# Performance work log

Hardware: AMD Instinct MI355X
Metric: run time of the kernel (lower is better)

Reference implementation:

```python
import math
import jax, jax.numpy as jnp
from jax import lax

D_MODEL = 1024
BATCH = 4
SEQ = 8192
DEPTH = 2

MLA_HEADS = 8
MLA_NOPE = 64
MLA_ROPE = 32
MLA_QK = MLA_NOPE + MLA_ROPE
MLA_V = 64
MLA_Q_RANK = 384
MLA_KV_RANK = 256
ROPE_BASE = 10000.0
Q_BLOCK = 128

GLA_HEADS = 4
GLA_DK = 64
GLA_DV = 128
GLA_GATE_RANK = 16
GLA_TAU = 16.0
GLA_CHUNK = 64

S5_CH = 512
S5_GROUP = 16
S5_GROUPS = S5_CH // S5_GROUP
S5_STATE = 64
S5_DT_MIN = 0.001
S5_DT_MAX = 0.1

N_BRANCH = 3
BRANCH_W = 512
D_FF = 4 * D_MODEL
EPS = 1e-6

IN_SIZES = (MLA_Q_RANK, MLA_KV_RANK, MLA_ROPE,
            GLA_HEADS * GLA_DK, GLA_HEADS * GLA_DK, GLA_HEADS * GLA_DV, GLA_GATE_RANK, GLA_HEADS * GLA_DV,
            S5_CH,
            N_BRANCH * D_MODEL)
D_IN = sum(IN_SIZES)


def rms_norm(x, g):
    xf = x.astype(jnp.float32)
    y = xf * lax.rsqrt(jnp.mean(xf * xf, axis=-1, keepdims=True) + EPS)
    return (y * g.astype(jnp.float32)).astype(x.dtype)


def rope(x, cos, sin):
    x1, x2 = jnp.split(x, 2, axis=-1)
    return jnp.concatenate([x1 * cos - x2 * sin, x1 * sin + x2 * cos], axis=-1)


def split_in(z):
    idx = []
    acc = 0
    for s in IN_SIZES[:-1]:
        acc += s
        idx.append(acc)
    return jnp.split(z, idx, axis=-1)


def mla_mixer(h_cq, h_ckv, k_pe, q_norm_g, w_uq, kv_norm_g, w_ukv, q_head_g, k_head_g, cos, sin):
    B, L, _ = h_cq.shape
    dt = h_cq.dtype
    q = (rms_norm(h_cq, q_norm_g) @ w_uq).reshape(B, L, MLA_HEADS, MLA_QK)
    kv = (rms_norm(h_ckv, kv_norm_g) @ w_ukv).reshape(B, L, MLA_HEADS, MLA_NOPE + MLA_V)
    k_nope, v = kv[..., :MLA_NOPE], kv[..., MLA_NOPE:]
    k = jnp.concatenate([k_nope, jnp.broadcast_to(k_pe[:, :, None, :], (B, L, MLA_HEADS, MLA_ROPE))], axis=-1)
    q = rms_norm(q, q_head_g)
    k = rms_norm(k, k_head_g)
    c4, s4 = cos[:, None, :].astype(dt), sin[:, None, :].astype(dt)
    q = jnp.concatenate([q[..., :MLA_NOPE], rope(q[..., MLA_NOPE:], c4, s4)], axis=-1)
    k = jnp.concatenate([k[..., :MLA_NOPE], rope(k[..., MLA_NOPE:], c4, s4)], axis=-1)
    q = q.transpose(0, 2, 1, 3)
    k = k.transpose(0, 2, 1, 3)
    v = v.transpose(0, 2, 1, 3)
    n_blk = L // Q_BLOCK
    qb = q.reshape(B, MLA_HEADS, n_blk, Q_BLOCK, MLA_QK).transpose(2, 0, 1, 3, 4)
    key_pos = jnp.arange(L)
    scale = MLA_QK ** -0.5

    def attend(args):
        qi, blk = args
        s = jnp.einsum('bhqd,bhkd->bhqk', qi, k).astype(jnp.float32) * scale
        q_pos = blk * Q_BLOCK + jnp.arange(Q_BLOCK)
        mask = key_pos[None, :] <= q_pos[:, None]
        s = jnp.where(mask, s, jnp.finfo(jnp.float32).min)
        p = jax.nn.softmax(s, axis=-1)
        return jnp.einsum('bhqk,bhkd->bhqd', p.astype(v.dtype), v)

    o = lax.map(attend, (qb, jnp.arange(n_blk)))
    return o.transpose(1, 0, 3, 2, 4).reshape(B, L, MLA_HEADS * MLA_V)


def gla_mixer(q, k, v, g_lr, r, w_gate, b_gate, out_g):
    B, L, _ = q.shape
    dt = q.dtype
    n_ch = L // GLA_CHUNK
    f32 = jnp.float32

    def chunks(t, d):
        return t.astype(f32).reshape(B, n_ch, GLA_CHUNK, GLA_HEADS, d).transpose(0, 3, 1, 2, 4)

    log_a = jax.nn.log_sigmoid(g_lr.astype(f32) @ w_gate.astype(f32) + b_gate.astype(f32)) / GLA_TAU
    qc = chunks(q, GLA_DK) * (GLA_DK ** -0.5)
    kc = chunks(k, GLA_DK)
    vc = chunks(v, GLA_DV)
    bc = jnp.cumsum(chunks(log_a, GLA_DK), axis=3)
    b_last = bc[..., -1:, :]
    q_t = qc * jnp.exp(bc)
    k_t = kc * jnp.exp(-bc)
    k_end = kc * jnp.exp(b_last - bc)
    causal = jnp.tril(jnp.ones((GLA_CHUNK, GLA_CHUNK), dtype=bool))
    a_intra = jnp.where(causal, jnp.einsum('bhncd,bhnsd->bhncs', q_t, k_t), 0.0)
    o_intra = jnp.einsum('bhncs,bhnse->bhnce', a_intra, vc)
    d_state = jnp.einsum('bhncd,bhnce->bhnde', k_end, vc)
    decay = jnp.exp(b_last[..., 0, :])

    def step(S, inp):
        dS_n, dec_n = inp
        return dec_n[..., None] * S + dS_n, S

    S0 = jnp.zeros((B, GLA_HEADS, GLA_DK, GLA_DV), f32)
    _, S_prev = lax.scan(step, S0, (jnp.moveaxis(d_state, 2, 0), jnp.moveaxis(decay, 2, 0)))
    S_prev = jnp.moveaxis(S_prev, 0, 2)
    o = o_intra + jnp.einsum('bhncd,bhnde->bhnce', q_t, S_prev)
    o = o.transpose(0, 2, 3, 1, 4).reshape(B, L, GLA_HEADS, GLA_DV)
    o = rms_norm(o, out_g) * jax.nn.silu(r.astype(f32)).reshape(B, L, GLA_HEADS, GLA_DV)
    return o.reshape(B, L, GLA_HEADS * GLA_DV).astype(dt)


def diag_combine(e1, e2):
    a1, b1 = e1
    a2, b2 = e2
    return a1 * a2, a2 * b1 + b2


def s5_mixer(u, lam_re, lam_im, b_re, b_im, c_re, c_im, d, log_dt, w_glu, b_glu):
    B, L, _ = u.shape
    f32 = jnp.float32
    uf = u.astype(f32).reshape(B, L, S5_GROUPS, S5_GROUP)
    lam = lax.complex(jnp.minimum(lam_re.astype(f32), -1e-4), lam_im.astype(f32))
    step = jnp.exp(log_dt.astype(f32))[:, None]
    lam_bar = jnp.exp(lam * step)
    b_bar = ((lam_bar - 1.0) / lam)[..., None] * lax.complex(b_re.astype(f32), b_im.astype(f32))
    bu = lax.complex(jnp.einsum('blgi,gpi->blgp', uf, jnp.real(b_bar)),
                     jnp.einsum('blgi,gpi->blgp', uf, jnp.imag(b_bar)))
    a = jnp.broadcast_to(lam_bar, bu.shape)
    _, states = lax.associative_scan(diag_combine, (a, bu), axis=1)
    y = (jnp.einsum('blgp,gip->blgi', jnp.real(states), c_re.astype(f32))
         - jnp.einsum('blgp,gip->blgi', jnp.imag(states), c_im.astype(f32))
         + d.astype(f32) * uf)
    y = jax.nn.gelu(y.reshape(B, L, S5_CH))
    y = y * jax.nn.sigmoid(y @ w_glu.astype(f32) + b_glu.astype(f32))
    return y.astype(u.dtype)


def setup_inputs(seed: int = 0) -> dict:
    key = jax.random.key(seed)
    ks = iter(jax.random.split(key, 40))
    f32 = jnp.float32

    def nrm(shape, scale):
        return jax.random.normal(next(ks), shape, f32) * scale

    def gain(shape):
        return 1.0 + 0.02 * jax.random.normal(next(ks), shape, f32)

    n_idx = jnp.arange(S5_STATE, dtype=f32)
    return {
        'x': nrm((BATCH, SEQ, D_MODEL), 1.0),
        'norm1_g': gain((DEPTH, D_MODEL)),
        'w_in': nrm((DEPTH, D_MODEL, D_IN), D_MODEL ** -0.5),
        'mla_q_norm_g': gain((DEPTH, MLA_Q_RANK)),
        'mla_w_uq': nrm((DEPTH, MLA_Q_RANK, MLA_HEADS * MLA_QK), MLA_Q_RANK ** -0.5),
        'mla_kv_norm_g': gain((DEPTH, MLA_KV_RANK)),
        'mla_w_ukv': nrm((DEPTH, MLA_KV_RANK, MLA_HEADS * (MLA_NOPE + MLA_V)), MLA_KV_RANK ** -0.5),
        'mla_q_head_g': gain((DEPTH, MLA_QK)),
        'mla_k_head_g': gain((DEPTH, MLA_QK)),
        'gla_w_gate': nrm((DEPTH, GLA_GATE_RANK, GLA_HEADS * GLA_DK), GLA_GATE_RANK ** -0.5),
        'gla_b_gate': nrm((DEPTH, GLA_HEADS * GLA_DK), 0.1),
        'gla_out_g': gain((DEPTH, GLA_DV)),
        's5_lam_re': -0.5 + nrm((DEPTH, S5_GROUPS, S5_STATE), 0.01),
        's5_lam_im': jnp.pi * n_idx + nrm((DEPTH, S5_GROUPS, S5_STATE), 0.01),
        's5_b_re': nrm((DEPTH, S5_GROUPS, S5_STATE, S5_GROUP), (2 * S5_GROUP) ** -0.5),
        's5_b_im': nrm((DEPTH, S5_GROUPS, S5_STATE, S5_GROUP), (2 * S5_GROUP) ** -0.5),
        's5_c_re': nrm((DEPTH, S5_GROUPS, S5_GROUP, S5_STATE), S5_STATE ** -0.5),
        's5_c_im': nrm((DEPTH, S5_GROUPS, S5_GROUP, S5_STATE), S5_STATE ** -0.5),
        's5_d': nrm((DEPTH, S5_GROUPS, S5_GROUP), 1.0),
        's5_log_dt': jax.random.uniform(next(ks), (DEPTH, S5_GROUPS), f32,
                                        minval=math.log(S5_DT_MIN), maxval=math.log(S5_DT_MAX)),
        's5_w_glu': nrm((DEPTH, S5_CH, S5_CH), S5_CH ** -0.5),
        's5_b_glu': nrm((DEPTH, S5_CH), 0.01),
        'w_br_mla': nrm((DEPTH, BRANCH_W, D_MODEL), BRANCH_W ** -0.5),
        'w_br_gla': nrm((DEPTH, BRANCH_W, D_MODEL), BRANCH_W ** -0.5),
        'w_br_s5': nrm((DEPTH, BRANCH_W, D_MODEL), BRANCH_W ** -0.5),
        'gate_b': nrm((DEPTH, N_BRANCH * D_MODEL), 0.01),
        'w_out': nrm((DEPTH, D_MODEL, D_MODEL), D_MODEL ** -0.5),
        'norm2_g': gain((DEPTH, D_MODEL)),
        'w_ff1': nrm((DEPTH, D_MODEL, D_FF), D_MODEL ** -0.5),
        'w_ff2': nrm((DEPTH, D_FF, D_MODEL), D_FF ** -0.5),
    }


def reference(x, norm1_g, w_in, mla_q_norm_g, mla_w_uq, mla_kv_norm_g, mla_w_ukv, mla_q_head_g,
              mla_k_head_g, gla_w_gate, gla_b_gate, gla_out_g, s5_lam_re, s5_lam_im, s5_b_re, s5_b_im,
              s5_c_re, s5_c_im, s5_d, s5_log_dt, s5_w_glu, s5_b_glu, w_br_mla, w_br_gla, w_br_s5, gate_b,
              w_out, norm2_g, w_ff1, w_ff2):
    B, L, D = x.shape
    pos = jnp.arange(L, dtype=jnp.float32)
    inv_freq = ROPE_BASE ** (-jnp.arange(0, MLA_ROPE, 2, dtype=jnp.float32) / MLA_ROPE)
    ang = pos[:, None] * inv_freq[None, :]
    cos, sin = jnp.cos(ang), jnp.sin(ang)
    for l in range(DEPTH):
        h = rms_norm(x, norm1_g[l])
        z = h @ w_in[l]
        (cq, ckv, kpe, gq, gk, gv, glr, gr, su, gates) = split_in(z)
        kpe = rope(kpe, cos.astype(kpe.dtype), sin.astype(kpe.dtype)) * 1.0 if False else kpe
        o_a = mla_mixer(cq, ckv, kpe, mla_q_norm_g[l], mla_w_uq[l], mla_kv_norm_g[l], mla_w_ukv[l],
                        mla_q_head_g[l], mla_k_head_g[l], cos, sin)
        o_b = gla_mixer(gq, gk, gv, glr, gr, gla_w_gate[l], gla_b_gate[l], gla_out_g[l])
        o_c = s5_mixer(su, s5_lam_re[l], s5_lam_im[l], s5_b_re[l], s5_b_im[l], s5_c_re[l], s5_c_im[l],
                       s5_d[l], s5_log_dt[l], s5_w_glu[l], s5_b_glu[l])
        g = jax.nn.sigmoid(gates + gate_b[l]).reshape(B, L, N_BRANCH, D)
        merged = (g[:, :, 0] * (o_a @ w_br_mla[l])
                  + g[:, :, 1] * (o_b @ w_br_gla[l])
                  + g[:, :, 2] * (o_c @ w_br_s5[l]))
        x = x + merged @ w_out[l]
        h2 = rms_norm(x, norm2_g[l])
        x = x + jnp.square(jax.nn.relu(h2 @ w_ff1[l])) @ w_ff2[l]
    return x
```

## Files before the change

### kernel.hip

```cpp
#include <hip/hip_runtime.h>
#include <hip/hip_cooperative_groups.h>
#include <cstdio>
#include <cstdint>
namespace cg = cooperative_groups;

#define DI __device__ __forceinline__
typedef unsigned short bf16_t;
typedef short bf16x8 __attribute__((ext_vector_type(8)));
typedef short s16x4 __attribute__((ext_vector_type(4)));
typedef float f32x4 __attribute__((ext_vector_type(4)));
typedef float f32x16 __attribute__((ext_vector_type(16)));

constexpr int T_ = 32768, L_ = 8192, D_ = 1024, DIN = 5808, DFF = 4096;
constexpr int ZLD = 2736;
constexpr int C_CQ = 0, C_CKV = 384, C_KPE = 640, C_GQ = 672, C_GK = 928, C_GV = 1184, C_GLR = 1696, C_GR = 1712, C_SU = 2224;
constexpr float EPS = 1e-6f;
constexpr int NTHR = 512;
constexpr int LDS_BYTES = 147456;
constexpr int LDS_UNIT_OFF = LDS_BYTES - 16;

constexpr size_t OFF_Z = 0;
constexpr size_t OFF_QRAW = 179306496;
constexpr size_t OFF_KVRAW = OFF_QRAW + 50331648;
constexpr size_t OFF_KPE2 = OFF_KVRAW + 67108864;
constexpr size_t OFF_EOA = OFF_KPE2 + 16777216;
constexpr size_t OFF_H = OFF_EOA + 33554432;
constexpr size_t OFF_GS = OFF_H + 67108864;
constexpr size_t OFF_UA = OFF_GS + 33554432;
constexpr size_t OFF_W = OFF_UA + 50331648;
constexpr size_t W_IN = 0, W_UQ = W_IN + (size_t)DIN * 1024, W_UKV = W_UQ + 768 * 384, W_GLU = W_UKV + 1024 * 256,
                 W_BR = W_GLU + 512 * 512, W_OUT = W_BR + 3 * 1024 * 512, W_END = W_OUT + 1024 * 1024;
constexpr size_t OFF_MATS = OFF_W + ((W_END * 2 + 255) / 256) * 256;
constexpr size_t OFF_MY = OFF_MATS + 32 * 256 * 256 * 2;
constexpr size_t OFF_ROPE = OFF_MY + 32 * 256 * 384 * 2;
constexpr size_t OFF_GDEC = OFF_ROPE + 2 * 8192 * 16 * 4;
constexpr size_t OFF_CTL = OFF_GDEC + 2048 * 64 * 4;
constexpr size_t WS_END = OFF_CTL + 4096;
constexpr size_t OFF_FFH = OFF_Z;
constexpr size_t OFF_MERGED = OFF_QRAW;
constexpr size_t OFF_SCR = OFF_GS;
constexpr size_t OFF_WFF1 = OFF_UA, OFF_WFF2 = OFF_UA + (size_t)4096 * 1024 * 2;
static_assert(WS_END <= 536870912ull, "workspace");
static_assert((size_t)T_ * 4096 * 2 <= OFF_KPE2, "ffh overlay");

struct Params { const float* in[30]; float* out; unsigned char* ws; int ph_lo, ph_hi; };

struct Ctx {
  const Params& P;
  const float* const* in; float* out; unsigned char* ws;
  int layer;
  DI const float* inp(int i, size_t per_layer) const { return P.in[i] + (size_t)layer * per_layer; }
};

DI bf16_t f2bf(float x) { unsigned u = __float_as_uint(x); u += 0x7fffu + ((u >> 16) & 1u); return (bf16_t)(u >> 16); }
DI float bf2f(bf16_t b) { return __uint_as_float(((unsigned)b) << 16); }
DI unsigned pack2(float lo, float hi) { return (unsigned)f2bf(lo) | ((unsigned)f2bf(hi) << 16); }
DI float wave_sum(float v) {
#pragma unroll
  for (int o = 32; o; o >>= 1) v += __shfl_xor(v, o);
  return v;
}
DI float sigmoidf_(float x) { return 1.f / (1.f + __expf(-x)); }
DI void store4bf(bf16_t* p, const f32x4& v) { uint2 w; w.x = pack2(v[0], v[1]); w.y = pack2(v[2], v[3]); *(uint2*)p = w; }
DI f32x4 load4bf(const bf16_t* p) { uint2 w = *(const uint2*)p; f32x4 v; v[0] = __uint_as_float(w.x << 16); v[1] = __uint_as_float(w.x & 0xffff0000u); v[2] = __uint_as_float(w.y << 16); v[3] = __uint_as_float(w.y & 0xffff0000u); return v; }

constexpr int BK = 64, HALF = 128, HT = HALF * BK;
DI int lds_byte(int r, int c) { int st = (r >> 4) * 2 + (c >> 5), rr = r & 15, cc = c & 31, ob = rr * 64 + cc * 2; return st * 1024 + (ob ^ (((ob >> 9) & 1) << 5)); }
DI void stage_rc(int b, int& R, int& C) { int st = b / 1024, sb = b % 1024, swz = sb ^ (((sb >> 9) & 1) << 5); R = (st >> 1) * 16 + swz / 64; C = (st & 1) * 32 + (swz % 64) / 2; }

#define FOR_ACC(...) \
  _Pragma("unroll") for (int ai = 0; ai < 2; ++ai) _Pragma("unroll") for (int m = 0; m < 4; ++m) { const int row = brow + ai * 128 + wr * 64 + m * 16 + fr; \
  _Pragma("unroll") for (int bj = 0; bj < 2; ++bj) _Pragma("unroll") for (int n = 0; n < 2; ++n) { const int col = bcol + bj * 128 + wc * 32 + n * 16 + fq * 4; const f32x4 v = acc[ai][bj][m][n]; __VA_ARGS__ } asm volatile("" ::: "memory"); }

template <int lda, int ldb, int K, class Epi>
DI void gemm_tile(const bf16_t* __restrict__ A, const bf16_t* __restrict__ Bt, int brow, int bcol, const Epi& epi) {
  extern __shared__ __attribute__((aligned(16))) unsigned char smem[];
  bf16_t* shm = (bf16_t*)smem;
#define SA(b, h) (shm + ((b) * 2 + (h)) * HT)
#define SB(b, h) (shm + (4 + (b) * 2 + (h)) * HT)
#define STAGE(P, BASE, LD, VO, br, kt) do { const char* _g = (const char*)((BASE) + (long)(br) * (LD) + (long)(kt) * BK); \
    for (int _i = 0; _i < 2; ++_i) { \
      __builtin_amdgcn_global_load_lds((const unsigned*)(_g + VO[_i]), (unsigned*)((char*)(P) + tidx * 16 + _i * 8192), 16, 0, 0); } } while (0)
#define LDA(dst, b, h) for (int m = 0; m < 4; ++m) for (int k = 0; k < 2; ++k) \
    dst[m][k] = *reinterpret_cast<const bf16x8*>((char*)SA(b, h) + lds_byte(wr * 64 + m * 16 + fr, k * 32 + fq * 8))
#define LDB(dst, b, h) for (int n = 0; n < 2; ++n) for (int k = 0; k < 2; ++k) \
    dst[n][k] = *reinterpret_cast<const bf16x8*>((char*)SB(b, h) + lds_byte(wc * 32 + n * 16 + fr, k * 32 + fq * 8))
#define MMA(ai, bj, At, Bf) do { __builtin_amdgcn_s_setprio(1); \
    for (int m = 0; m < 4; ++m) for (int n = 0; n < 2; ++n) for (int k = 0; k < 2; ++k) \
      acc[ai][bj][m][n] = __builtin_amdgcn_mfma_f32_16x16x32_bf16(Bf[n][k], At[m][k], acc[ai][bj][m][n], 0, 0, 0); \
    __builtin_amdgcn_s_setprio(0); } while (0)
#define WAIT_V(n) asm volatile("s_waitcnt vmcnt(" #n ")" ::: "memory")
#define WAIT_L(n) asm volatile("s_waitcnt lgkmcnt(" #n ")" ::: "memory")
#define BAR __builtin_amdgcn_s_barrier()
#define SCHED __builtin_amdgcn_sched_barrier(0)
  int tidx; asm volatile("v_mov_b32 %0, %1" : "=v"(tidx) : "v"(threadIdx.x));
  const int wid = tidx >> 6, lane = tidx & 63, wr = wid >> 2, wc = wid & 3, fr = lane & 15, fq = lane >> 4;
  f32x4 acc[2][2][4][2] = {};
  bf16x8 At[4][2], B0[2][2], B1[2][2];
  const int nt = K / BK;
  unsigned voA[2], voB[2];
  for (int i = 0; i < 2; ++i) { int r_, c_; stage_rc(tidx * 16 + i * 8192, r_, c_); voA[i] = (unsigned)(r_ * lda + c_) * 2u; voB[i] = (unsigned)(r_ * ldb + c_) * 2u; }
  asm volatile("s_waitcnt vmcnt(0) lgkmcnt(0)" ::: "memory");
  __builtin_amdgcn_s_barrier();
  STAGE(SB(0, 0), Bt, ldb, voB, bcol, 0); STAGE(SA(0, 0), A, lda, voA, brow, 0);
  STAGE(SB(0, 1), Bt, ldb, voB, bcol + HALF, 0); STAGE(SA(0, 1), A, lda, voA, brow + HALF, 0);
  if (wr == 1) BAR;
  WAIT_V(4); BAR;
  STAGE(SB(1, 0), Bt, ldb, voB, bcol, 1); STAGE(SA(1, 0), A, lda, voA, brow, 1); STAGE(SB(1, 1), Bt, ldb, voB, bcol + HALF, 1);
  WAIT_V(6); BAR;
// ... 160 lines not shown
  float* Kt = ci + 1024;
  float* dv = Kt + 4096;
  const int tid = threadIdx.x;
  bf16_t* ME = (bf16_t*)(c.ws + OFF_MATS);
  bf16_t* MY = (bf16_t*)(c.ws + OFF_MY);
  for (int g = blockIdx.x; g < 32; g += gridDim.x) {
    __syncthreads();
    if (tid < 64) {
      const int p = tid;
      const float lre = fminf(c.inp(12, 2048)[g * 64 + p], -1e-4f), lim = c.inp(13, 2048)[g * 64 + p];
      const float step = expf(c.inp(19, 32)[g]);
      for (int d = 0; d <= 16; ++d) { const float mag = expf(lre * step * d); float s, co; sincosf(lim * step * d, &s, &co); lp_re[d * 64 + p] = mag * co; lp_im[d * 64 + p] = mag * s; }
      const float nr = lp_re[64 + p] - 1.f, ni = lp_im[64 + p];
      const float den = 1.f / (lre * lre + lim * lim);
      const float kr = (nr * lre + ni * lim) * den, ki = (ni * lre - nr * lim) * den;
      for (int i = 0; i < 16; ++i) { const float br = c.inp(14, 32768)[(g * 64 + p) * 16 + i], bi = c.inp(15, 32768)[(g * 64 + p) * 16 + i]; bb_re[p * 16 + i] = kr * br - ki * bi; bb_im[p * 16 + i] = kr * bi + ki * br; }
    }
    for (int i = tid; i < 1024; i += NTHR) { cr[i] = c.inp(16, 32768)[g * 1024 + i]; ci[i] = c.inp(17, 32768)[g * 1024 + i]; }
    if (tid < 16) dv[tid] = c.inp(18, 512)[g * 16 + tid];
    __syncthreads();
    for (int idx = tid; idx < 4096; idx += NTHR) {
      const int d = idx >> 8, i = (idx >> 4) & 15, i2 = idx & 15; float s = 0.f;
      for (int p = 0; p < 64; ++p) { const float lr = lp_re[d * 64 + p], li = lp_im[d * 64 + p], br = bb_re[p * 16 + i2], bi = bb_im[p * 16 + i2];
        const float wre = lr * br - li * bi, wim = lr * bi + li * br; s += cr[i * 64 + p] * wre - ci[i * 64 + p] * wim; }
      Kt[idx] = s;
    }
    __syncthreads();
    for (int idx = tid; idx < 256 * 384; idx += NTHR) {
      const int n = idx / 384, k = idx % 384, j = n >> 4, i = n & 15; float val;
      if (k < 256) { const int j2 = k >> 4, i2 = k & 15; val = (j >= j2) ? Kt[((j - j2) * 16 + i) * 16 + i2] + ((j == j2 && i == i2) ? dv[i] : 0.f) : 0.f; }
      else if (k < 320) { const int p = k - 256; val = cr[i * 64 + p] * lp_re[(j + 1) * 64 + p] - ci[i * 64 + p] * lp_im[(j + 1) * 64 + p]; }
      else { const int p = k - 320; val = -(cr[i * 64 + p] * lp_im[(j + 1) * 64 + p] + ci[i * 64 + p] * lp_re[(j + 1) * 64 + p]); }
      MY[(size_t)g * 256 * 384 + idx] = f2bf(val);
    }
    for (int idx = tid; idx < 256 * 256; idx += NTHR) {
      const int n = idx >> 8, k = idx & 255, j2 = k >> 4, i2 = k & 15; float val = 0.f;
      if (n < 128) { const int p = n & 63; const float lr = lp_re[(15 - j2) * 64 + p], li = lp_im[(15 - j2) * 64 + p], br = bb_re[p * 16 + i2], bi = bb_im[p * 16 + i2];
        val = (n < 64) ? (lr * br - li * bi) : (lr * bi + li * br); }
      ME[(size_t)g * 65536 + idx] = f2bf(val);
    }
  }
}

DI void rope_table(const Ctx& c) {
  float* cs = (float*)(c.ws + OFF_ROPE); float* sn = cs + 8192 * 16;
  for (int idx = blockIdx.x * NTHR + threadIdx.x; idx < 8192 * 16; idx += gridDim.x * NTHR) {
    const int pos = idx >> 4, i = idx & 15;
    const float invf = powf(10000.f, -(float)(2 * i) / 32.f);
    const float ang = (float)pos * invf;
    cs[idx] = (float)cos((double)ang); sn[idx] = (float)sin((double)ang);
  }
}

DI void gla_bc(const Ctx& c, const bf16_t* Z, int t0, int h, float* glr_s, float* wg_s, float* bc_s) {
  const int tid = threadIdx.x;
  const float* wg = c.inp(9, 16 * 256); const float* bg = c.inp(10, 256);
  for (int idx = tid; idx < 1024; idx += NTHR) { const int cc = idx >> 4, r = idx & 15; glr_s[idx] = bf2f(Z[(size_t)(t0 + cc) * ZLD + C_GLR + r]); wg_s[idx] = wg[(idx >> 6) * 256 + h * 64 + (idx & 63)]; }
  __syncthreads();
  for (int idx = tid; idx < 4096; idx += NTHR) {
    const int cc = idx >> 6, d = idx & 63; float a = bg[h * 64 + d];
#pragma unroll
    for (int r = 0; r < 16; ++r) a += glr_s[cc * 16 + r] * wg_s[r * 64 + d];
    bc_s[idx] = (fminf(a, 0.f) - log1pf(expf(-fabsf(a)))) * (1.f / 16.f);
  }
  __syncthreads();
  if (tid < 64) { float run = 0.f; for (int cc = 0; cc < 64; ++cc) { run += bc_s[cc * 64 + tid]; bc_s[cc * 64 + tid] = run; } }
  __syncthreads();
}

DI void gla_pass1(const Ctx& c, int unit) {
  extern __shared__ __attribute__((aligned(16))) unsigned char smem[];
  float* glr_s = (float*)smem; float* wg_s = glr_s + 1024; float* bc_s = wg_s + 1024; float* ke_s = bc_s + 4096; float* v_s = ke_s + 4096;
  const bf16_t* Z = (const bf16_t*)(c.ws + OFF_Z);
  int tid_; asm volatile("v_mov_b32 %0, %1" : "=v"(tid_) : "v"(threadIdx.x));
  const int tid = tid_, n = unit & 127, bh = unit >> 7, h = bh & 3, b = bh >> 2, t0 = b * L_ + n * 64;
  __syncthreads();
  gla_bc(c, Z, t0, h, glr_s, wg_s, bc_s);
  for (int idx = tid; idx < 4096; idx += NTHR) { const int cc = idx >> 6, d = idx & 63; ke_s[idx] = bf2f(Z[(size_t)(t0 + cc) * ZLD + C_GK + h * 64 + d]) * __expf(bc_s[63 * 64 + d] - bc_s[idx]); }
  for (int idx = tid; idx < 8192; idx += NTHR) { const int cc = idx >> 7, e = idx & 127; v_s[idx] = bf2f(Z[(size_t)(t0 + cc) * ZLD + C_GV + h * 128 + e]); }
  __syncthreads();
  const int e = tid & 127, d0 = (tid >> 7) * 16;
  float a[16];
#pragma unroll
  for (int i = 0; i < 16; ++i) a[i] = 0.f;
  for (int cc = 0; cc < 64; ++cc) {
    const float vv = v_s[cc * 128 + e];
#pragma unroll
    for (int i = 0; i < 16; ++i) a[i] += vv * ke_s[cc * 64 + d0 + i];
  }
  bf16_t* GS = (bf16_t*)(c.ws + OFF_GS) + (size_t)unit * 8192;
#pragma unroll
  for (int i = 0; i < 16; ++i) GS[(d0 + i) * 128 + e] = f2bf(a[i]);
  if (tid < 64) ((float*)(c.ws + OFF_GDEC))[unit * 64 + tid] = __expf(bc_s[63 * 64 + tid]);
}

DI void gla_scan(const Ctx& c) {
  bf16_t* GS = (bf16_t*)(c.ws + OFF_GS); const float* dec = (const float*)(c.ws + OFF_GDEC);
  for (int idx = blockIdx.x * NTHR + threadIdx.x; idx < 16 * 8192; idx += gridDim.x * NTHR) {
    const int bh = idx >> 13, ed = idx & 8191, d = ed >> 7;
    float S = 0.f;
    bf16_t* p = GS + (size_t)bh * 128 * 8192 + ed; const float* dp = dec + bh * 128 * 64 + d;
#pragma unroll 8
    for (int n = 0; n < 128; ++n) { const float ds = bf2f(p[(size_t)n * 8192]); const float dc = dp[n * 64]; p[(size_t)n * 8192] = f2bf(S); S = dc * S + ds; }
  }
}

DI void gla_pass3(const Ctx& c, int unit) {
  extern __shared__ __attribute__((aligned(16))) unsigned char smem[];
  float* glr_s = (float*)smem; float* wg_s = glr_s + 1024; float* bc_s = wg_s + 1024;
  float* A_s = (float*)smem;
  float* qt_s = (float*)smem + 6144;
  float* kt_s = qt_s + 4160;
  float* v_s = kt_s + 4096;
  float* S_s = v_s + 8192;
  float* red_s = S_s + 8192;
  bf16_t* Z = (bf16_t*)(c.ws + OFF_Z);
  int tid_; asm volatile("v_mov_b32 %0, %1" : "=v"(tid_) : "v"(threadIdx.x));
  const int tid = tid_, n = unit & 127, bh = unit >> 7, h = bh & 3, b = bh >> 2, t0 = b * L_ + n * 64;
  __syncthreads();
  gla_bc(c, Z, t0, h, glr_s, wg_s, bc_s);
  for (int idx = tid; idx < 4096; idx += NTHR) {
    const int cc = idx >> 6, d = idx & 63; const float bcv = bc_s[idx];
    qt_s[cc * 65 + d] = bf2f(Z[(size_t)(t0 + cc) * ZLD + C_GQ + h * 64 + d]) * 0.125f * __expf(bcv);
    kt_s[idx] = bf2f(Z[(size_t)(t0 + cc) * ZLD + C_GK + h * 64 + d]) * __expf(-bcv);
  }
  const bf16_t* GS = (const bf16_t*)(c.ws + OFF_GS) + (size_t)unit * 8192;
  for (int idx = tid; idx < 8192; idx += NTHR) { const int cc = idx >> 7, e = idx & 127; v_s[idx] = bf2f(Z[(size_t)(t0 + cc) * ZLD + C_GV + h * 128 + e]); S_s[idx] = bf2f(GS[idx]); }
  __syncthreads();
  const int cc = tid & 63, wg8 = tid >> 6;
  {
    float a[8];
#pragma unroll
    for (int i = 0; i < 8; ++i) a[i] = 0.f;
    for (int d = 0; d < 64; ++d) { const float qv = qt_s[cc * 65 + d];
#pragma unroll
      for (int i = 0; i < 8; ++i) a[i] += qv * kt_s[(wg8 * 8 + i) * 64 + d]; }
#pragma unroll
    for (int i = 0; i < 8; ++i) { const int s = wg8 * 8 + i; A_s[cc * 65 + s] = (s <= cc) ? a[i] : 0.f; }
  }
  __syncthreads();
  const int e0 = wg8 * 16;
  float o[16];
#pragma unroll
  for (int i = 0; i < 16; ++i) o[i] = 0.f;
  for (int s = 0; s < 64; ++s) { const float av = A_s[cc * 65 + s];
#pragma unroll
    for (int i = 0; i < 16; ++i) o[i] += av * v_s[s * 128 + e0 + i]; }
  for (int d = 0; d < 64; ++d) { const float qv = qt_s[cc * 65 + d];
#pragma unroll
    for (int i = 0; i < 16; ++i) o[i] += qv * S_s[d * 128 + e0 + i]; }
  float ss = 0.f;
#pragma unroll
  for (int i = 0; i < 16; ++i) ss += o[i] * o[i];
  red_s[wg8 * 64 + cc] = ss;
  __syncthreads();
  float tot = 0.f;
#pragma unroll
  for (int i = 0; i < 8; ++i) tot += red_s[i * 64 + cc];
  const float rinv = rsqrtf(tot * (1.f / 128.f) + EPS);
  const float* og = c.inp(11, 128);
  const bf16_t* rp = Z + (size_t)(t0 + cc) * ZLD + C_GR + h * 128 + e0;
  bf16_t* op = Z + (size_t)(t0 + cc) * ZLD + C_GV + h * 128 + e0;
#pragma unroll
  for (int q = 0; q < 4; ++q) {
    const f32x4 r = load4bf(rp + q * 4); f32x4 w;
#pragma unroll
    for (int i = 0; i < 4; ++i) { const float rv = r[i]; w[i] = o[q * 4 + i] * rinv * og[e0 + q * 4 + i] * (rv / (1.f + __expf(-rv))); }
    store4bf(op + q * 4, w);
  }
}

DI void s5_scan(const Ctx& c) {
  const float* E = (const float*)(c.ws + OFF_EOA); bf16_t* UA = (bf16_t*)(c.ws + OFF_UA);
  const int idx = blockIdx.x * NTHR + threadIdx.x;
  if (idx >= 8192) return;
  const int p = idx & 63, b = (idx >> 6) & 3, g = idx >> 8;
  const float lre = fminf(c.inp(12, 2048)[g * 64 + p], -1e-4f), lim = c.inp(13, 2048)[g * 64 + p];
  const float step = expf(c.inp(19, 32)[g]);
  const float mag = expf(lre * step * 16.f); float sn, cs; sincosf(lim * step * 16.f, &sn, &cs);
  const float ar = mag * cs, ai = mag * sn;
  float sr = 0.f, si = 0.f;
  const size_t row0 = (size_t)g * 2048 + (size_t)b * 512;
#pragma unroll 8
  for (int ch = 0; ch < 512; ++ch) {
    const float er = E[(row0 + ch) * 128 + p], ei = E[(row0 + ch) * 128 + 64 + p];
    UA[(row0 + ch) * 384 + 256 + p] = f2bf(sr); UA[(row0 + ch) * 384 + 320 + p] = f2bf(si);
    const float nr = ar * sr - ai * si + er, ni = ar * si + ai * sr + ei; sr = nr; si = ni;
  }
}

DI void mla_finalize(const Ctx& c, int first_block, int nblocks) {
  const int wave = threadIdx.x >> 6, lane = threadIdx.x & 63;
  const bf16_t* Z = (const bf16_t*)(c.ws + OFF_Z);
  bf16_t* Q = (bf16_t*)(c.ws + OFF_QRAW); bf16_t* KV = (bf16_t*)(c.ws + OFF_KVRAW); bf16_t* KP = (bf16_t*)(c.ws + OFF_KPE2);
  const float* cs = (const float*)(c.ws + OFF_ROPE); const float* sn = cs + 8192 * 16;
  const float* qg = c.inp(7, 96); const float* kg = c.inp(8, 96);
  const float qg0 = qg[lane], qg1 = qg[64 + (lane & 31)], kg0 = kg[lane], kg1 = kg[64 + (lane & 31)];
  const float qscale = 0.10206207261596575f * 1.4426950408889634f;
  for (int t = (blockIdx.x - first_block) * 8 + wave; t < T_; t += nblocks * 8) {
    const int pos = t & (L_ - 1);
    float ss = 0.f;
#pragma unroll
    for (int i = 0; i < 6; ++i) { const float v = bf2f(Z[(size_t)t * ZLD + C_CQ + lane + 64 * i]); ss += v * v; }
    const float rsq = rsqrtf(wave_sum(ss) * (1.f / 384.f) + EPS);
    ss = 0.f;
#pragma unroll
    for (int i = 0; i < 4; ++i) { const float v = bf2f(Z[(size_t)t * ZLD + C_CKV + lane + 64 * i]); ss += v * v; }
    const float rskv = rsqrtf(wave_sum(ss) * (1.f / 256.f) + EPS);
    const float cv = cs[pos * 16 + (lane & 15)], sv = sn[pos * 16 + (lane & 15)];
    const float kpe = (lane < 32) ? bf2f(Z[(size_t)t * ZLD + C_KPE + lane]) : 0.f;
    for (int h = 0; h < 8; ++h) {
      bf16_t* qp = Q + (size_t)t * 768 + h * 96;
      const float a0 = bf2f(qp[lane]) * rsq;
      const float a1 = (lane < 32) ? bf2f(qp[64 + lane]) * rsq : 0.f;
      const float rq = rsqrtf(wave_sum(a0 * a0 + a1 * a1) * (1.f / 96.f) + EPS);
      const float n0 = a0 * rq * qg0;
      float n1 = a1 * rq * qg1;
      { const float oth = __shfl_xor(n1, 16); n1 = (lane < 16) ? (n1 * cv - oth * sv) : (oth * sv + n1 * cv); }
      qp[lane] = f2bf(n0 * qscale);
      if (lane < 32) qp[64 + lane] = f2bf(n1 * qscale);
      bf16_t* kp = KV + (size_t)t * 1024 + h * 128;
      const float k0 = bf2f(kp[lane]) * rskv;
      const float rk = rsqrtf(wave_sum(k0 * k0 + kpe * kpe) * (1.f / 96.f) + EPS);
      kp[lane] = f2bf(k0 * rk * kg0);
      float p1 = kpe * rk * kg1;
      { const float oth = __shfl_xor(p1, 16); p1 = (lane < 16) ? (p1 * cv - oth * sv) : (oth * sv + p1 * cv); }
      if (lane < 32) KP[((size_t)t * 8 + h) * 32 + lane] = f2bf(p1);
      kp[64 + lane] = f2bf(bf2f(kp[64 + lane]) * rskv);
    }
  }
}

constexpr int KSTR = 104, VSTR = 72;
constexpr int KS_BYTES = 64 * KSTR * 2, VT_BYTES = 64 * VSTR * 2;
DI bf16x8 pack8(const f32x16& x, int s) {
  union { unsigned u[4]; bf16x8 v; } r;
  r.u[0] = pack2(x[8 * s + 0], x[8 * s + 1]); r.u[1] = pack2(x[8 * s + 2], x[8 * s + 3]); r.u[2] = pack2(x[8 * s + 4], x[8 * s + 5]); r.u[3] = pack2(x[8 * s + 6], x[8 * s + 7]);
  return r.v;
}
DI void attn_unit(const Ctx& c, int unit) {
  extern __shared__ __attribute__((aligned(16))) unsigned char smem[];
  int tid_; asm volatile("v_mov_b32 %0, %1" : "=v"(tid_) : "v"(threadIdx.x));
  const int tid = tid_, wave = tid >> 6, lane = tid & 63, l32 = lane & 31, hb = lane >> 5;
  const int qb = 31 - (unit >> 5), bh = unit & 31, b = bh >> 3, h = bh & 7;
  const size_t tb = (size_t)b * L_;
  const bf16_t* Q = (const bf16_t*)(c.ws + OFF_QRAW); const bf16_t* KV = (const bf16_t*)(c.ws + OFF_KVRAW); const bf16_t* KP = (const bf16_t*)(c.ws + OFF_KPE2);
  bf16_t* OA = (bf16_t*)(c.ws + OFF_EOA);
  const int q0 = qb * 256, qw0 = q0 + wave * 32;
  bf16x8 qf[6];
#pragma unroll
  for (int s = 0; s < 6; ++s) qf[s] = *(const bf16x8*)(Q + (tb + qw0 + l32) * 768 + h * 96 + s * 16 + hb * 8);
  f32x16 ot[2];
#pragma unroll
  for (int i = 0; i < 16; ++i) { ot[0][i] = 0.f; ot[1][i] = 0.f; }
  float mrun = -1e30f, lrun = 0.f;
  const int nkt = (q0 + 256) / 64;
  const int kn_row = tid >> 3, kn_ch = tid & 7, kp_row = tid >> 2, kp_ch = tid & 3, v_key = tid & 63, v_ch = tid >> 6;
  uint4 rkn, rkp = {0, 0, 0, 0}, rv;
  auto gload = [&](int k0) {
    rkn = *(const uint4*)(KV + (tb + k0 + kn_row) * 1024 + h * 128 + kn_ch * 8);
    if (tid < 256) rkp = *(const uint4*)(KP + ((tb + k0 + kp_row) * 8 + h) * 32 + kp_ch * 8);
    rv = *(const uint4*)(KV + (tb + k0 + v_key) * 1024 + h * 128 + 64 + v_ch * 8);
  };
  auto lstore = [&](int buf) {
    unsigned char* ks = smem + buf * KS_BYTES; bf16_t* vt = (bf16_t*)(smem + 2 * KS_BYTES + buf * VT_BYTES);
    *(uint4*)(ks + (kn_row * KSTR + kn_ch * 8) * 2) = rkn;
    if (tid < 256) *(uint4*)(ks + (kp_row * KSTR + 64 + kp_ch * 8) * 2) = rkp;
    const unsigned w[4] = {rv.x, rv.y, rv.z, rv.w};
#pragma unroll
    for (int i = 0; i < 4; ++i) { vt[(v_ch * 8 + 2 * i) * VSTR + v_key] = (bf16_t)(w[i] & 0xffffu); vt[(v_ch * 8 + 2 * i + 1) * VSTR + v_key] = (bf16_t)(w[i] >> 16); }
  };
  __syncthreads();
  gload(0); lstore(0);
  __syncthreads();
  for (int kt = 0; kt < nkt; ++kt) {
    const int k0 = kt * 64, buf = kt & 1;
    if (kt + 1 < nkt) gload(k0 + 64);
    if (k0 <= qw0 + 31) {
      const unsigned char* ks = smem + buf * KS_BYTES; const bf16_t* vt = (const bf16_t*)(smem + 2 * KS_BYTES + buf * VT_BYTES);
      f32x16 st[2];
#pragma unroll
// ... 47 lines not shown
#pragma unroll
  for (int dt = 0; dt < 2; ++dt)
#pragma unroll
    for (int g4 = 0; g4 < 4; ++g4) {
      f32x4 v; v[0] = ot[dt][g4 * 4 + 0] * inv; v[1] = ot[dt][g4 * 4 + 1] * inv; v[2] = ot[dt][g4 * 4 + 2] * inv; v[3] = ot[dt][g4 * 4 + 3] * inv;
      store4bf(op + dt * 32 + 8 * g4 + 4 * hb, v);
    }
}

constexpr int N_PH_LAYER = 11;
DI int next_unit(unsigned* ctr) {
  extern __shared__ __attribute__((aligned(16))) unsigned char smem[];
  volatile int* su = (volatile int*)(smem + LDS_UNIT_OFF);
  __syncthreads();
  if (threadIdx.x == 0) *su = (int)atomicAdd(ctr, 1u);
  __syncthreads();
  return *su;
}

DI void run_phase(const Ctx& c, int k) {
  unsigned char* ws = c.ws;
  bf16_t* Z = (bf16_t*)(ws + OFF_Z); bf16_t* H = (bf16_t*)(ws + OFF_H); bf16_t* W = (bf16_t*)(ws + OFF_W); bf16_t* UA = (bf16_t*)(ws + OFF_UA);
  const int G = gridDim.x, vcu = vcu_id();
  const float* xsrc = (c.layer == 0) ? c.in[0] : c.out;
  switch (k) {
    case 0: {
      rmsnorm_rows(xsrc, c.inp(1, 1024), H);
      if (c.layer == 0) rope_table(c);
      s5_mats(c);
      xpose_cvt(c.inp(2, (size_t)1024 * DIN), 1024, DIN, W + W_IN, nullptr);
      xpose_cvt(c.inp(4, 384 * 768), 384, 768, W + W_UQ, c.inp(3, 384));
      xpose_cvt(c.inp(6, 256 * 1024), 256, 1024, W + W_UKV, c.inp(5, 256));
      xpose_cvt(c.inp(20, 512 * 512), 512, 512, W + W_GLU, nullptr);
      xpose_cvt(c.inp(22, 512 * 1024), 512, 1024, W + W_BR, nullptr);
      xpose_cvt(c.inp(23, 512 * 1024), 512, 1024, W + W_BR + 1024 * 512, nullptr);
      xpose_cvt(c.inp(24, 512 * 1024), 512, 1024, W + W_BR + 2 * 1024 * 512, nullptr);
      xpose_cvt(c.inp(26, 1024 * 1024), 1024, 1024, W + W_OUT, nullptr);
    } break;
    case 1: {
      const EpiG1 e{Z, UA};
      for (int u = vcu; u < 128 * 11; u += G) gemm_tile<1024, 1024, 1024>(H, W + W_IN, (u / 11) * 256, (u % 11) * 256, e);
    } break;
    case 2: {
      for (int u = vcu; u < 896 + 256 + 2048; u += G) {
        if (u < 384) { const EpiP2 e{0, (bf16_t*)(ws + OFF_QRAW), 768, nullptr}; gemm_tile<ZLD, 384, 384>(Z + C_CQ, W + W_UQ, (u / 3) * 256, (u % 3) * 256, e); }
        else if (u < 896) { const int v = u - 384; const EpiP2 e{0, (bf16_t*)(ws + OFF_KVRAW), 1024, nullptr}; gemm_tile<ZLD, 256, 256>(Z + C_CKV, W + W_UKV, (v / 4) * 256, (v % 4) * 256, e); }
        else if (u < 1152) { const int v = u - 896, g = v >> 3, pm = v & 7; const EpiP2 e{1, nullptr, 0, (float*)(ws + OFF_EOA) + (size_t)g * 2048 * 128};
          gemm_tile<384, 256, 256>(UA + (size_t)g * 2048 * 384, (const bf16_t*)(ws + OFF_MATS) + (size_t)g * 65536, pm * 256, 0, e); }
        else gla_pass1(c, u - 1152);
      }
    } break;
    case 3: {
      gla_scan(c);
      if (blockIdx.x < 16) s5_scan(c); else mla_finalize(c, 16, G - 16);
    } break;
    case 4: {
      unsigned* ctr = (unsigned*)(ws + OFF_CTL) + c.layer;
      for (;;) {
        const int u = next_unit(ctr);
        if (u >= 1024 + 256 + 2048) break;
        if (u < 1024) attn_unit(c, u);
        else if (u < 1280) { const int v = u - 1024, g = v >> 3, pm = v & 7; const EpiS5Y e{Z, g};
          gemm_tile<384, 384, 384>(UA + (size_t)g * 2048 * 384, (const bf16_t*)(ws + OFF_MY) + (size_t)g * 256 * 384, pm * 256, 0, e); }
        else gla_pass3(c, u - 1280);
      }
    } break;
    case 5: {
      const EpiGLU e{Z, c.inp(21, 512)};
      for (int u = vcu; u < 256; u += G) gemm_tile<ZLD, 512, 512>(Z + C_SU, W + W_GLU, (u / 2) * 256, (u % 2) * 256, e);
    } break;
    case 6: {
      uint2* scr = (uint2*)(ws + OFF_SCR) + (size_t)blockIdx.x * 16384;
      bf16_t* M = (bf16_t*)(ws + OFF_MERGED);
      for (int u = vcu; u < 512; u += G) {
        const int brow = (u / 4) * 256, bcol = (u % 4) * 256;
        for (int br = 0; br < 3; ++br) {
          const EpiP6 e0{0, scr, M, c.inp(25, 3072) + br * 1024, br};
          if (br == 0) gemm_tile<512, 512, 512>((const bf16_t*)(ws + OFF_EOA), W + W_BR, brow, bcol, e0);
          else gemm_tile<ZLD, 512, 512>(br == 1 ? Z + C_GV : Z + C_GR, W + W_BR + (size_t)br * 1024 * 512, brow, bcol, e0);
          const EpiP6 e1{1, scr, M, c.inp(25, 3072) + br * 1024, br};
          gemm_tile<1024, 1024, 1024>(H, W + W_IN + (size_t)(ZLD + br * 1024) * 1024, brow, bcol, e1);
        }
      }
    } break;
    case 7: {
      const EpiResid e{xsrc, c.out};
      for (int u = vcu; u < 512; u += G) gemm_tile<1024, 1024, 1024>((const bf16_t*)(ws + OFF_MERGED), W + W_OUT, (u / 4) * 256, (u % 4) * 256, e);
    } break;
    case 8: {
      rmsnorm_rows(c.out, c.inp(27, 1024), H);
      xpose_cvt(c.inp(28, (size_t)1024 * 4096), 1024, 4096, (bf16_t*)(ws + OFF_WFF1), nullptr);
      xpose_cvt(c.inp(29, (size_t)4096 * 1024), 4096, 1024, (bf16_t*)(ws + OFF_WFF2), nullptr);
    } break;
    case 9: {
      const EpiRelu2 e{(bf16_t*)(ws + OFF_FFH)};
      for (int u = vcu; u < 128 * 16; u += G) gemm_tile<1024, 1024, 1024>(H, (const bf16_t*)(ws + OFF_WFF1), (u / 16) * 256, (u % 16) * 256, e);
    } break;
    case 10: {
      const EpiResid e{c.out, c.out};
      for (int u = vcu; u < 512; u += G) gemm_tile<4096, 4096, 4096>((const bf16_t*)(ws + OFF_FFH), (const bf16_t*)(ws + OFF_WFF2), (u / 4) * 256, (u % 4) * 256, e);
    } break;
  }
}

__global__ void __launch_bounds__(NTHR) mega(Params p) {
  cg::grid_group grid = cg::this_grid();
  Ctx c{p, p.in, p.out, p.ws, 0};
// ... 44 lines not shown
```

Before: 6.511 ms.

## Parallelize S5 and GLA decay scans, vectorize GLA loads, dynamic MLA finalize

The S5 state scan moves from 16 blocks of sequential 512-step threads to 128 blocks, each splitting its 512 steps into eight segments that are combined with a power-of-A carry. The GLA gate cumulative sum switches from a single 64-thread serial loop to a segmented parallel prefix, and all GLA bf16 loads become 16-byte vector loads. MLA finalize now pulls per-unit work from an atomic counter and batches its loads up front, and bf16 packing uses the hardware convert. The risks are extra barriers, new counter slots in OFF_CTL that must be reset, and slightly different rounding from the builtin conversion and fast log.

```diff
diff --git a/kernel.hip b/kernel.hip
--- a/kernel.hip
+++ b/kernel.hip
@@ -54,7 +54,9 @@
 
 DI bf16_t f2bf(float x) { unsigned u = __float_as_uint(x); u += 0x7fffu + ((u >> 16) & 1u); return (bf16_t)(u >> 16); }
 DI float bf2f(bf16_t b) { return __uint_as_float(((unsigned)b) << 16); }
-DI unsigned pack2(float lo, float hi) { return (unsigned)f2bf(lo) | ((unsigned)f2bf(hi) << 16); }
+typedef __bf16 bf2_t __attribute__((ext_vector_type(2)));
+typedef float f32x2 __attribute__((ext_vector_type(2)));
+DI unsigned pack2(float lo, float hi) { f32x2 v; v.x = lo; v.y = hi; return __builtin_bit_cast(unsigned, __builtin_convertvector(v, bf2_t)); }
 DI float wave_sum(float v) {
 #pragma unroll
   for (int o = 32; o; o >>= 1) v += __shfl_xor(v, o);
@@ -321,19 +323,38 @@
   }
 }
 
-DI void gla_bc(const Ctx& c, const bf16_t* Z, int t0, int h, float* glr_s, float* wg_s, float* bc_s) {
-  const int tid = threadIdx.x;
+DI void unpack8(const uint4& w, float* f) {
+  f[0] = __uint_as_float(w.x << 16); f[1] = __uint_as_float(w.x & 0xffff0000u); f[2] = __uint_as_float(w.y << 16); f[3] = __uint_as_float(w.y & 0xffff0000u);
+  f[4] = __uint_as_float(w.z << 16); f[5] = __uint_as_float(w.z & 0xffff0000u); f[6] = __uint_as_float(w.w << 16); f[7] = __uint_as_float(w.w & 0xffff0000u);
+}
+DI void gla_bc(const Ctx& c, const bf16_t* Z, int t0, int h, int tid, float* glr_s, float* wg_s, float* bc_s) {
   const float* wg = c.inp(9, 16 * 256); const float* bg = c.inp(10, 256);
-  for (int idx = tid; idx < 1024; idx += NTHR) { const int cc = idx >> 4, r = idx & 15; glr_s[idx] = bf2f(Z[(size_t)(t0 + cc) * ZLD + C_GLR + r]); wg_s[idx] = wg[(idx >> 6) * 256 + h * 64 + (idx & 63)]; }
-  __syncthreads();
-  for (int idx = tid; idx < 4096; idx += NTHR) {
-    const int cc = idx >> 6, d = idx & 63; float a = bg[h * 64 + d];
-#pragma unroll
-    for (int r = 0; r < 16; ++r) a += glr_s[cc * 16 + r] * wg_s[r * 64 + d];
-    bc_s[idx] = (fminf(a, 0.f) - log1pf(expf(-fabsf(a)))) * (1.f / 16.f);
-  }
-  __syncthreads();
-  if (tid < 64) { float run = 0.f; for (int cc = 0; cc < 64; ++cc) { run += bc_s[cc * 64 + tid]; bc_s[cc * 64 + tid] = run; } }
+  if (tid < 128) { const int cc = tid >> 1, r0 = (tid & 1) * 8; const uint4 w = *(const uint4*)(Z + (size_t)(t0 + cc) * ZLD + C_GLR + r0); float f[8]; unpack8(w, f);
+#pragma unroll
+    for (int i = 0; i < 8; ++i) glr_s[cc * 16 + r0 + i] = f[i]; }
+  for (int idx = tid; idx < 1024; idx += NTHR) wg_s[idx] = wg[(idx >> 6) * 256 + h * 64 + (idx & 63)];
+  __syncthreads();
+  const int d = tid & 63, seg = tid >> 6;
+  const float bgv = bg[h * 64 + d];
+  float wv[16];
+#pragma unroll
+  for (int r = 0; r < 16; ++r) wv[r] = wg_s[r * 64 + d];
+  float run = 0.f, loc[8];
+#pragma unroll
+  for (int i = 0; i < 8; ++i) {
+    const int cc = seg * 8 + i; float a = bgv;
+#pragma unroll
+    for (int r = 0; r < 16; ++r) a += glr_s[cc * 16 + r] * wv[r];
+    run += (fminf(a, 0.f) - __logf(1.f + __expf(-fabsf(a)))) * (1.f / 16.f);
+    loc[i] = run;
+  }
+  __syncthreads();
+  glr_s[seg * 64 + d] = run;
+  __syncthreads();
+  float off = 0.f;
+  for (int s2 = 0; s2 < seg; ++s2) off += glr_s[s2 * 64 + d];
+#pragma unroll
+  for (int i = 0; i < 8; ++i) bc_s[(seg * 8 + i) * 64 + d] = loc[i] + off;
   __syncthreads();
 }
 
@@ -344,9 +365,14 @@
   int tid_; asm volatile("v_mov_b32 %0, %1" : "=v"(tid_) : "v"(threadIdx.x));
   const int tid = tid_, n = unit & 127, bh = unit >> 7, h = bh & 3, b = bh >> 2, t0 = b * L_ + n * 64;
   __syncthreads();
-  gla_bc(c, Z, t0, h, glr_s, wg_s, bc_s);
-  for (int idx = tid; idx < 4096; idx += NTHR) { const int cc = idx >> 6, d = idx & 63; ke_s[idx] = bf2f(Z[(size_t)(t0 + cc) * ZLD + C_GK + h * 64 + d]) * __expf(bc_s[63 * 64 + d] - bc_s[idx]); }
-  for (int idx = tid; idx < 8192; idx += NTHR) { const int cc = idx >> 7, e = idx & 127; v_s[idx] = bf2f(Z[(size_t)(t0 + cc) * ZLD + C_GV + h * 128 + e]); }
+  gla_bc(c, Z, t0, h, tid, glr_s, wg_s, bc_s);
+  { const int cc = tid >> 3, d0 = (tid & 7) * 8; const uint4 w = *(const uint4*)(Z + (size_t)(t0 + cc) * ZLD + C_GK + h * 64 + d0); float f[8]; unpack8(w, f);
+#pragma unroll
+    for (int i = 0; i < 8; ++i) ke_s[cc * 64 + d0 + i] = f[i] * __expf(bc_s[63 * 64 + d0 + i] - bc_s[cc * 64 + d0 + i]); }
+#pragma unroll
+  for (int k = 0; k < 2; ++k) { const int idx8 = tid + k * NTHR, cc = idx8 >> 4, e0 = (idx8 & 15) * 8; const uint4 w = *(const uint4*)(Z + (size_t)(t0 + cc) * ZLD + C_GV + h * 128 + e0); float f[8]; unpack8(w, f);
+#pragma unroll
+    for (int i = 0; i < 8; ++i) v_s[cc * 128 + e0 + i] = f[i]; }
   __syncthreads();
   const int e = tid & 127, d0 = (tid >> 7) * 16;
   float a[16];
@@ -387,14 +413,19 @@
   int tid_; asm volatile("v_mov_b32 %0, %1" : "=v"(tid_) : "v"(threadIdx.x));
   const int tid = tid_, n = unit & 127, bh = unit >> 7, h = bh & 3, b = bh >> 2, t0 = b * L_ + n * 64;
   __syncthreads();
-  gla_bc(c, Z, t0, h, glr_s, wg_s, bc_s);
-  for (int idx = tid; idx < 4096; idx += NTHR) {
-    const int cc = idx >> 6, d = idx & 63; const float bcv = bc_s[idx];
-    qt_s[cc * 65 + d] = bf2f(Z[(size_t)(t0 + cc) * ZLD + C_GQ + h * 64 + d]) * 0.125f * __expf(bcv);
-    kt_s[idx] = bf2f(Z[(size_t)(t0 + cc) * ZLD + C_GK + h * 64 + d]) * __expf(-bcv);
-  }
+  gla_bc(c, Z, t0, h, tid, glr_s, wg_s, bc_s);
+  { const int cr = tid >> 3, d0 = (tid & 7) * 8;
+    const uint4 wq = *(const uint4*)(Z + (size_t)(t0 + cr) * ZLD + C_GQ + h * 64 + d0), wk = *(const uint4*)(Z + (size_t)(t0 + cr) * ZLD + C_GK + h * 64 + d0);
+    float fq_[8], fk_[8]; unpack8(wq, fq_); unpack8(wk, fk_);
+#pragma unroll
+    for (int i = 0; i < 8; ++i) { const float bcv = bc_s[cr * 64 + d0 + i]; const float ex = __expf(bcv); qt_s[cr * 65 + d0 + i] = fq_[i] * 0.125f * ex; kt_s[cr * 64 + d0 + i] = fk_[i] * __builtin_amdgcn_rcpf(ex); } }
   const bf16_t* GS = (const bf16_t*)(c.ws + OFF_GS) + (size_t)unit * 8192;
-  for (int idx = tid; idx < 8192; idx += NTHR) { const int cc = idx >> 7, e = idx & 127; v_s[idx] = bf2f(Z[(size_t)(t0 + cc) * ZLD + C_GV + h * 128 + e]); S_s[idx] = bf2f(GS[idx]); }
+#pragma unroll
+  for (int k = 0; k < 2; ++k) { const int idx8 = tid + k * NTHR, cr = idx8 >> 4, e0 = (idx8 & 15) * 8;
+    const uint4 wv = *(const uint4*)(Z + (size_t)(t0 + cr) * ZLD + C_GV + h * 128 + e0), wS = *(const uint4*)(GS + idx8 * 8);
+    float fv[8], fs[8]; unpack8(wv, fv); unpack8(wS, fs);
+#pragma unroll
+    for (int i = 0; i < 8; ++i) { v_s[cr * 128 + e0 + i] = fv[i]; S_s[idx8 * 8 + i] = fs[i]; } }
   __syncthreads();
   const int cc = tid & 63, wg8 = tid >> 6;
   {
@@ -440,25 +471,39 @@
 }
 
 DI void s5_scan(const Ctx& c) {
+  extern __shared__ __attribute__((aligned(16))) unsigned char smem[];
+  float* end_s = (float*)smem;
   const float* E = (const float*)(c.ws + OFF_EOA); bf16_t* UA = (bf16_t*)(c.ws + OFF_UA);
-  const int idx = blockIdx.x * NTHR + threadIdx.x;
-  if (idx >= 8192) return;
-  const int p = idx & 63, b = (idx >> 6) & 3, g = idx >> 8;
+  const int tid = threadIdx.x, p = tid & 63, seg = tid >> 6, g = blockIdx.x >> 2, b = blockIdx.x & 3;
   const float lre = fminf(c.inp(12, 2048)[g * 64 + p], -1e-4f), lim = c.inp(13, 2048)[g * 64 + p];
   const float step = expf(c.inp(19, 32)[g]);
   const float mag = expf(lre * step * 16.f); float sn, cs; sincosf(lim * step * 16.f, &sn, &cs);
   const float ar = mag * cs, ai = mag * sn;
+  const size_t row0 = (size_t)g * 2048 + (size_t)b * 512 + (size_t)seg * 64;
   float sr = 0.f, si = 0.f;
-  const size_t row0 = (size_t)g * 2048 + (size_t)b * 512;
-#pragma unroll 8
-  for (int ch = 0; ch < 512; ++ch) {
+#pragma unroll 16
+  for (int ch = 0; ch < 64; ++ch) {
+    const float er = E[(row0 + ch) * 128 + p], ei = E[(row0 + ch) * 128 + 64 + p];
+    const float nr = ar * sr - ai * si + er, ni = ar * si + ai * sr + ei; sr = nr; si = ni;
+  }
+  __syncthreads();
+  end_s[(seg * 64 + p) * 2] = sr; end_s[(seg * 64 + p) * 2 + 1] = si;
+  __syncthreads();
+  float a64r = ar, a64i = ai;
+#pragma unroll
+  for (int q = 0; q < 6; ++q) { const float nr = a64r * a64r - a64i * a64i, ni = 2.f * a64r * a64i; a64r = nr; a64i = ni; }
+  sr = 0.f; si = 0.f;
+  for (int s2 = 0; s2 < seg; ++s2) { const float er = end_s[(s2 * 64 + p) * 2], ei = end_s[(s2 * 64 + p) * 2 + 1]; const float nr = a64r * sr - a64i * si + er, ni = a64r * si + a64i * sr + ei; sr = nr; si = ni; }
+#pragma unroll 16
+  for (int ch = 0; ch < 64; ++ch) {
     const float er = E[(row0 + ch) * 128 + p], ei = E[(row0 + ch) * 128 + 64 + p];
     UA[(row0 + ch) * 384 + 256 + p] = f2bf(sr); UA[(row0 + ch) * 384 + 320 + p] = f2bf(si);
     const float nr = ar * sr - ai * si + er, ni = ar * si + ai * sr + ei; sr = nr; si = ni;
   }
-}
-
-DI void mla_finalize(const Ctx& c, int first_block, int nblocks) {
+  __syncthreads();
+}
+
+DI void mla_finalize_unit(const Ctx& c, int unit) {
   const int wave = threadIdx.x >> 6, lane = threadIdx.x & 63;
   const bf16_t* Z = (const bf16_t*)(c.ws + OFF_Z);
   bf16_t* Q = (bf16_t*)(c.ws + OFF_QRAW); bf16_t* KV = (bf16_t*)(c.ws + OFF_KVRAW); bf16_t* KP = (bf16_t*)(c.ws + OFF_KPE2);
@@ -466,36 +511,46 @@
   const float* qg = c.inp(7, 96); const float* kg = c.inp(8, 96);
   const float qg0 = qg[lane], qg1 = qg[64 + (lane & 31)], kg0 = kg[lane], kg1 = kg[64 + (lane & 31)];
   const float qscale = 0.10206207261596575f * 1.4426950408889634f;
-  for (int t = (blockIdx.x - first_block) * 8 + wave; t < T_; t += nblocks * 8) {
+  for (int ti = 0; ti < 8; ++ti) {
+    const int t = unit * 64 + wave * 8 + ti;
     const int pos = t & (L_ - 1);
+    float cqv[6], ckv[4], a0[8], a1[8], k0[8], vv[8];
+    const bf16_t* zr = Z + (size_t)t * ZLD; const bf16_t* qr = Q + (size_t)t * 768; const bf16_t* kr = KV + (size_t)t * 1024;
+#pragma unroll
+    for (int i = 0; i < 6; ++i) cqv[i] = bf2f(zr[C_CQ + lane + 64 * i]);
+#pragma unroll
+    for (int i = 0; i < 4; ++i) ckv[i] = bf2f(zr[C_CKV + lane + 64 * i]);
+    const float kpe = (lane < 32) ? bf2f(zr[C_KPE + lane]) : 0.f;
+#pragma unroll
+    for (int h = 0; h < 8; ++h) { a0[h] = bf2f(qr[h * 96 + lane]); a1[h] = (lane < 32) ? bf2f(qr[h * 96 + 64 + lane]) : 0.f; k0[h] = bf2f(kr[h * 128 + lane]); vv[h] = bf2f(kr[h * 128 + 64 + lane]); }
+    const float cv = cs[pos * 16 + (lane & 15)], sv = sn[pos * 16 + (lane & 15)];
     float ss = 0.f;
 #pragma unroll
-    for (int i = 0; i < 6; ++i) { const float v = bf2f(Z[(size_t)t * ZLD + C_CQ + lane + 64 * i]); ss += v * v; }
+    for (int i = 0; i < 6; ++i) ss += cqv[i] * cqv[i];
     const float rsq = rsqrtf(wave_sum(ss) * (1.f / 384.f) + EPS);
     ss = 0.f;
 #pragma unroll
-    for (int i = 0; i < 4; ++i) { const float v = bf2f(Z[(size_t)t * ZLD + C_CKV + lane + 64 * i]); ss += v * v; }
+    for (int i = 0; i < 4; ++i) ss += ckv[i] * ckv[i];
     const float rskv = rsqrtf(wave_sum(ss) * (1.f / 256.f) + EPS);
-    const float cv = cs[pos * 16 + (lane & 15)], sv = sn[pos * 16 + (lane & 15)];
-    const float kpe = (lane < 32) ? bf2f(Z[(size_t)t * ZLD + C_KPE + lane]) : 0.f;
+#pragma unroll
     for (int h = 0; h < 8; ++h) {
-      bf16_t* qp = Q + (size_t)t * 768 + h * 96;
-      const float a0 = bf2f(qp[lane]) * rsq;
-      const float a1 = (lane < 32) ? bf2f(qp[64 + lane]) * rsq : 0.f;
-      const float rq = rsqrtf(wave_sum(a0 * a0 + a1 * a1) * (1.f / 96.f) + EPS);
-      const float n0 = a0 * rq * qg0;
-      float n1 = a1 * rq * qg1;
+      const float x0 = a0[h] * rsq, x1 = a1[h] * rsq;
+      const float rq = rsqrtf(wave_sum(x0 * x0 + x1 * x1) * (1.f / 96.f) + EPS);
+      a0[h] = x0 * rq * qg0 * qscale;
+      float n1 = x1 * rq * qg1;
       { const float oth = __shfl_xor(n1, 16); n1 = (lane < 16) ? (n1 * cv - oth * sv) : (oth * sv + n1 * cv); }
-      qp[lane] = f2bf(n0 * qscale);
-      if (lane < 32) qp[64 + lane] = f2bf(n1 * qscale);
-      bf16_t* kp = KV + (size_t)t * 1024 + h * 128;
-      const float k0 = bf2f(kp[lane]) * rskv;
-      const float rk = rsqrtf(wave_sum(k0 * k0 + kpe * kpe) * (1.f / 96.f) + EPS);
-      kp[lane] = f2bf(k0 * rk * kg0);
+      a1[h] = n1 * qscale;
+      const float y0 = k0[h] * rskv;
+      const float rk = rsqrtf(wave_sum(y0 * y0 + kpe * kpe) * (1.f / 96.f) + EPS);
+      k0[h] = y0 * rk * kg0;
       float p1 = kpe * rk * kg1;
       { const float oth = __shfl_xor(p1, 16); p1 = (lane < 16) ? (p1 * cv - oth * sv) : (oth * sv + p1 * cv); }
-      if (lane < 32) KP[((size_t)t * 8 + h) * 32 + lane] = f2bf(p1);
-      kp[64 + lane] = f2bf(bf2f(kp[64 + lane]) * rskv);
+      cqv[0] = p1;
+      vv[h] = vv[h] * rskv;
+      bf16_t* qp = Q + (size_t)t * 768 + h * 96; bf16_t* kp = KV + (size_t)t * 1024 + h * 128;
+      qp[lane] = f2bf(a0[h]);
+      if (lane < 32) { qp[64 + lane] = f2bf(a1[h]); KP[((size_t)t * 8 + h) * 32 + lane] = f2bf(p1); }
+      kp[lane] = f2bf(k0[h]); kp[64 + lane] = f2bf(vv[h]);
     }
   }
 }
@@ -649,7 +704,9 @@
     } break;
     case 3: {
       gla_scan(c);
-      if (blockIdx.x < 16) s5_scan(c); else mla_finalize(c, 16, G - 16);
+      if (blockIdx.x < 128) s5_scan(c);
+      unsigned* ctr = (unsigned*)(ws + OFF_CTL) + 2 + c.layer;
+      for (;;) { const int u = next_unit(ctr); if (u >= 512) break; mla_finalize_unit(c, u); }
     } break;
     case 4: {
       unsigned* ctr = (unsigned*)(ws + OFF_CTL) + c.layer;
```

Result: faster. 5.757 ms (-11.6%).
